# Kernel optimization log

Measured on AMD Instinct MI355X. Metric: run time of the kernel, lower is better.

The kernel has to match this reference:

```python
"""Hybrid chunk-causal streaming-encoder trunk: DEPTH layers, each with parallel head groups.

Inputs: x (BATCH, SEQ, D_MODEL) float32, mem (BATCH, N_MEM, D_MODEL) float32, and per-layer
parameters stacked on a leading DEPTH axis. Output: (BATCH, SEQ, D_MODEL).
Per layer:
  x += 0.5 * SwiGLU_a(RMSNorm(x))                                  (macaron half-step, before mixing)
  h  = RMSNorm(x); one combined projection h @ W_in split into column groups for
       [retention | RG-LRU | GLA | HGRN2]; outputs concatenated -> W_out; x += that
  x += CrossAttn(RMSNorm(x), RMSNorm(mem))                          (4 heads, 256 memory tokens)
  x += 0.5 * SwiGLU_b(RMSNorm(x))                                  (macaron half-step, after mixing)
Final RMSNorm.
Chunk-causality (CHUNK frames): retention and GLA read their whole chunk plus all earlier frames;
RG-LRU and HGRN2 are strictly forward-in-time recurrences.
"""
import jax, jax.numpy as jnp
from jax import lax
import numpy as np

D_MODEL = 1024
BATCH = 16
SEQ = 4096
DEPTH = 4

CHUNK = 64
N_MEM = 256
N_GROUPS = 4
GROUP = D_MODEL // N_GROUPS
RET_HEADS = 4
RET_HD = GROUP // RET_HEADS
ROPE_BASE = 10000.0
LRU_WIDTH = GROUP
LRU_BLOCKS = 4
LRU_BD = LRU_WIDTH // LRU_BLOCKS
CONV_W = 4
LRU_C = 8.0
GLA_HEADS = 4
GLA_DK = GROUP // 2
GLA_DV = GROUP
GLA_RANK = 16
GLA_TAU = 16.0
HGRN_HEADS = 4
XA_HEADS = 4
XA_HD = D_MODEL // XA_HEADS
D_FF = 2816
EPS = 1e-6
IN_SPLITS = (GROUP, GROUP, GROUP, GROUP,
             LRU_WIDTH, LRU_WIDTH,
             GLA_DK, GLA_DK, GLA_DV, GLA_RANK, GLA_DV,
             GROUP, GROUP, GROUP, GROUP)
D_IN = 8 * GROUP + 2 * LRU_WIDTH + 2 * GLA_DK + 2 * GLA_DV + GLA_RANK


def rms_norm(x, g):
    xf = x.astype(jnp.float32)
    y = xf * lax.rsqrt(jnp.mean(xf * xf, axis=-1, keepdims=True) + EPS)
    return (y * g.astype(jnp.float32)).astype(x.dtype)


def head_norm(o):
    of = o.astype(jnp.float32)
    mu = jnp.mean(of, axis=-1, keepdims=True)
    var = jnp.mean(jnp.square(of - mu), axis=-1, keepdims=True)
    return ((of - mu) * lax.rsqrt(var + EPS)).astype(o.dtype)


def swiglu(x, w_gu, w_down):
    g, u = jnp.split(x @ w_gu, 2, axis=-1)
    return (jax.nn.silu(g) * u) @ w_down


def to_heads(t, n_heads):
    b, s, _ = t.shape
    return t.reshape(b, s, n_heads, -1).transpose(0, 2, 1, 3)


def from_heads(t):
    b, h, s, d = t.shape
    return t.transpose(0, 2, 1, 3).reshape(b, s, h * d)


def rope(t, cos, sin):
    t1, t2 = jnp.split(t, 2, axis=-1)
    return jnp.concatenate([t1 * cos - t2 * sin, t1 * sin + t2 * cos], axis=-1)


def chunk_gated_linear_attn(q, k, v, log_f, causal_in_chunk):
    """Chunkwise form of S_t = diag(f_t) S_{t-1} + k_t^T v_t, o_t = q_t S_t.
    q, k: (B,H,S,dk); v: (B,H,S,dv); log_f: (B,H,S,dk) <= 0.
    Inside a chunk, frames j,m interact with decay prod of f between them, exp(-|b_j - b_m|)
    (b = within-chunk cumulative log decay); if causal_in_chunk, only m <= j.
    Earlier chunks are read through the carried state. Returns (B,H,S,dv)."""
    b_, h_, s_, dk = q.shape
    dv = v.shape[-1]
    nc = s_ // CHUNK

    def to_chunks(t):
        return jnp.moveaxis(t.reshape(b_, h_, nc, CHUNK, t.shape[-1]), 2, 0)

    pos = jnp.arange(CHUNK)
    if causal_in_chunk:
        mask = pos[:, None] >= pos[None, :]
    else:
        mask = jnp.ones((CHUNK, CHUNK), dtype=bool)

    def step(state, inp):
        qc, kc, vc, gc = (t.astype(jnp.float32) for t in inp)
        cum = jnp.cumsum(gc, axis=2)
        decay = jnp.exp(-jnp.abs(cum[:, :, :, None, :] - cum[:, :, None, :, :]))
        decay = jnp.where(mask[None, None, :, :, None], decay, 0.0)
        scores = jnp.einsum("bhjd,bhmd,bhjmd->bhjm", qc, kc, decay)
        out = (jnp.einsum("bhjm,bhme->bhje", scores, vc)
               + jnp.einsum("bhjd,bhde->bhje", qc * jnp.exp(cum), state))
        last = cum[:, :, -1, :]
        state = (jnp.exp(last)[..., None] * state
                 + jnp.einsum("bhmd,bhme->bhde", kc * jnp.exp(last[:, :, None, :] - cum), vc))
        return state, out

    state0 = jnp.zeros((b_, h_, dk, dv), jnp.float32)
    _, out = lax.scan(step, state0, (to_chunks(q), to_chunks(k), to_chunks(v), to_chunks(log_f)))
    return jnp.moveaxis(out, 0, 2).reshape(b_, h_, s_, dv).astype(v.dtype)


def retention_group(q, k, v, g, cos, sin):
    qh = rope(to_heads(q, RET_HEADS), cos, sin)
    kh = rope(to_heads(k, RET_HEADS), cos, sin) * (RET_HD ** -0.5)
    vh = to_heads(v, RET_HEADS)
    log_gamma = jnp.log1p(-jnp.exp2(-5.0 - jnp.arange(RET_HEADS, dtype=jnp.float32)))
    log_f = jnp.broadcast_to(log_gamma[None, :, None, None], qh.shape)
    o = chunk_gated_linear_attn(qh, kh, vh, log_f, causal_in_chunk=False)
    return jax.nn.silu(g) * from_heads(head_norm(o))


def rglru_group(xb, gate, conv_w, conv_b, wa, ba, wx, bx, lam):
    b_, s_, w_ = xb.shape
    xc = lax.conv_general_dilated(xb, conv_w[:, None, :], window_strides=(1,),
                                  padding=[(CONV_W - 1, 0)],
                                  dimension_numbers=("NWC", "WIO", "NWC"),
                                  feature_group_count=w_) + conv_b
    xblk = xc.reshape(b_, s_, LRU_BLOCKS, LRU_BD)
    r = jax.nn.sigmoid(jnp.einsum("bsnd,nde->bsne", xblk, wa).reshape(b_, s_, w_) + ba)
    i = jax.nn.sigmoid(jnp.einsum("bsnd,nde->bsne", xblk, wx).reshape(b_, s_, w_) + bx)
    log_a = (LRU_C * r.astype(jnp.float32)) * jax.nn.log_sigmoid(lam.astype(jnp.float32))
    a = jnp.exp(log_a)
    u = jnp.sqrt(-jnp.expm1(2.0 * log_a)) * (i * xc).astype(jnp.float32)

    def combine(left, right):
        a1, b1 = left
        a2, b2 = right
        return a1 * a2, a2 * b1 + b2

    _, h = lax.associative_scan(combine, (a, u), axis=1)
    return h.astype(xb.dtype) * jax.nn.gelu(gate)


def gla_group(q, k, v, a_lr, g, w_a2, b_a):
    qh = to_heads(q, GLA_HEADS) * ((GLA_DK // GLA_HEADS) ** -0.5)
    kh = to_heads(k, GLA_HEADS)
    vh = to_heads(v, GLA_HEADS)
    a_pre = (a_lr @ w_a2 + b_a).astype(jnp.float32)
    log_f = to_heads(jax.nn.log_sigmoid(a_pre) / GLA_TAU, GLA_HEADS)
    o = chunk_gated_linear_attn(qh, kh, vh, log_f, causal_in_chunk=False)
    return jax.nn.silu(g) * from_heads(head_norm(o))


def hgrn2_group(q, f_pre, i, g, lb):
    fp = f_pre.astype(jnp.float32)
    lbf = lb.astype(jnp.float32)
    log_f = jnp.logaddexp(jnp.log(lbf), jnp.log1p(-lbf) + jax.nn.log_sigmoid(fp))
    k = ((1.0 - lbf) * jax.nn.sigmoid(-fp)).astype(q.dtype)
    qh = to_heads(jax.nn.silu(q), HGRN_HEADS)
    o = chunk_gated_linear_attn(qh, to_heads(k, HGRN_HEADS), to_heads(i, HGRN_HEADS),
                                to_heads(log_f, HGRN_HEADS), causal_in_chunk=True)
    return jax.nn.silu(g) * from_heads(head_norm(o))


def cross_attention(h, m, wq, wkv, wo):
    qh = to_heads(h @ wq, XA_HEADS)
    k, v = jnp.split(m @ wkv, 2, axis=-1)
    kh = to_heads(k, XA_HEADS)
    vh = to_heads(v, XA_HEADS)
    s = jnp.einsum("bhqd,bhkd->bhqk", qh, kh).astype(jnp.float32) * (XA_HD ** -0.5)
    p = jax.nn.softmax(s, axis=-1).astype(vh.dtype)
    return from_heads(jnp.einsum("bhqk,bhkd->bhqd", p, vh)) @ wo


def setup_inputs(seed: int = 0) -> dict:
    key = jax.random.key(seed)
    ks = iter(jax.random.split(key, 64))
    L = DEPTH

    def nrm(shape, fan_in):
        return jax.random.normal(next(ks), shape, jnp.float32) * (fan_in ** -0.5)

    def gain(shape):
        return 1.0 + 0.02 * jax.random.normal(next(ks), shape, jnp.float32)

    def small(shape):
        return 0.01 * jax.random.normal(next(ks), shape, jnp.float32)

    x = jax.random.normal(next(ks), (BATCH, SEQ, D_MODEL), jnp.float32)
    mem = jax.random.normal(next(ks), (BATCH, N_MEM, D_MODEL), jnp.float32)
    u = jax.random.uniform(next(ks), (L, LRU_WIDTH), jnp.float32, minval=0.9, maxval=0.999)
    s = u ** (1.0 / LRU_C)
    lru_lambda = jnp.log(s) - jnp.log1p(-s)
    return {
        "x": x,
        "mem": mem,
        "ffn1_norm": gain((L, D_MODEL)),
        "ffn1_w_gu": nrm((L, D_MODEL, 2 * D_FF), D_MODEL),
        "ffn1_w_down": nrm((L, D_FF, D_MODEL), D_FF),
        "mix_norm": gain((L, D_MODEL)),
        "w_in": nrm((L, D_MODEL, D_IN), D_MODEL),
        "w_out": nrm((L, N_GROUPS * GROUP, D_MODEL), N_GROUPS * GROUP),
        "lru_conv_w": nrm((L, CONV_W, LRU_WIDTH), CONV_W),
        "lru_conv_b": small((L, LRU_WIDTH)),
        "lru_wa": nrm((L, LRU_BLOCKS, LRU_BD, LRU_BD), LRU_BD),
        "lru_ba": small((L, LRU_WIDTH)),
        "lru_wx": nrm((L, LRU_BLOCKS, LRU_BD, LRU_BD), LRU_BD),
        "lru_bx": small((L, LRU_WIDTH)),
        "lru_lambda": lru_lambda,
        "gla_w_a2": nrm((L, GLA_RANK, GLA_DK), GLA_RANK),
        "gla_b_a": small((L, GLA_DK)),
        "hgrn_lb_logits": 0.1 * jax.random.normal(next(ks), (L, GROUP), jnp.float32),
        "xattn_norm": gain((L, D_MODEL)),
        "mem_norm": gain((L, D_MODEL)),
        "xattn_wq": nrm((L, D_MODEL, D_MODEL), D_MODEL),
        "xattn_wkv": nrm((L, D_MODEL, 2 * D_MODEL), D_MODEL),
        "xattn_wo": nrm((L, D_MODEL, D_MODEL), D_MODEL),
        "ffn2_norm": gain((L, D_MODEL)),
        "ffn2_w_gu": nrm((L, D_MODEL, 2 * D_FF), D_MODEL),
        "ffn2_w_down": nrm((L, D_FF, D_MODEL), D_FF),
        "final_norm": gain((D_MODEL,)),
    }


def reference(x, mem, ffn1_norm, ffn1_w_gu, ffn1_w_down, mix_norm, w_in, w_out,
              lru_conv_w, lru_conv_b, lru_wa, lru_ba, lru_wx, lru_bx, lru_lambda,
              gla_w_a2, gla_b_a, hgrn_lb_logits, xattn_norm, mem_norm,
              xattn_wq, xattn_wkv, xattn_wo, ffn2_norm, ffn2_w_gu, ffn2_w_down, final_norm):
    seq = x.shape[1]
    inv_freq = ROPE_BASE ** (-jnp.arange(RET_HD // 2, dtype=jnp.float32) / (RET_HD // 2))
    ang = jnp.arange(seq, dtype=jnp.float32)[:, None] * inv_freq[None, :]
    cos = jnp.cos(ang).astype(x.dtype)
    sin = jnp.sin(ang).astype(x.dtype)
    lb_cum = jnp.cumsum(jax.nn.softmax(hgrn_lb_logits.astype(jnp.float32), axis=0), axis=0)
    lb_all = lb_cum - lb_cum[0:1]
    split_at = [int(c) for c in np.cumsum(IN_SPLITS)[:-1]]

    for l in range(DEPTH):
        x = x + 0.5 * swiglu(rms_norm(x, ffn1_norm[l]), ffn1_w_gu[l], ffn1_w_down[l])
        h = rms_norm(x, mix_norm[l])
        (rq, rk, rv, rg, lx, lg, gq, gk, gv, ga, gg, hq, hf, hi, hg) = jnp.split(h @ w_in[l], split_at, axis=-1)
        y = jnp.concatenate([
            retention_group(rq, rk, rv, rg, cos, sin),
            rglru_group(lx, lg, lru_conv_w[l], lru_conv_b[l], lru_wa[l], lru_ba[l],
                        lru_wx[l], lru_bx[l], lru_lambda[l]),
            gla_group(gq, gk, gv, ga, gg, gla_w_a2[l], gla_b_a[l]),
            hgrn2_group(hq, hf, hi, hg, lb_all[l]),
        ], axis=-1)
        x = x + y @ w_out[l]
        x = x + cross_attention(rms_norm(x, xattn_norm[l]), rms_norm(mem, mem_norm[l]),
                                xattn_wq[l], xattn_wkv[l], xattn_wo[l])
        x = x + 0.5 * swiglu(rms_norm(x, ffn2_norm[l]), ffn2_w_gu[l], ffn2_w_down[l])
    return rms_norm(x, final_norm)
```

## Files before the change

### kernel.hip

```cpp
#include <hip/hip_runtime.h>
#include <hip/hip_cooperative_groups.h>
#include <cstdio>
#include <cstdint>
#include <cmath>
namespace cg = cooperative_groups;

#ifndef REP_MIX
#define REP_MIX 1
#endif
#ifndef REP_NORM
#define REP_NORM 1
#endif
#ifndef MK_ONE_LAUNCH
#define MK_ONE_LAUNCH 1
#endif

#define LAS __attribute__((address_space(3)))
typedef unsigned short bf16_t;
typedef short bf16x8 __attribute__((ext_vector_type(8)));
typedef float f32x4 __attribute__((ext_vector_type(4)));
typedef unsigned u32x4 __attribute__((ext_vector_type(4)));
typedef unsigned u32x2 __attribute__((ext_vector_type(2)));

constexpr int TT = 65536, DM = 1024, FF = 2816, DIN = 3344, DINP = 3584, NL = 4, SEQ = 4096;
constexpr float EPS = 1e-6f;
constexpr size_t MiB = 1u << 20;
constexpr size_t WS_ROPE = 1 * MiB;
constexpr size_t WS_W = 2 * MiB, LAYER_W = 50 * MiB;
constexpr size_t W_GU1 = 0, W_D1 = 11 * MiB, W_IN = W_D1 + 5632 * 1024, W_OUT = W_IN + 7 * MiB, W_Q = W_OUT + 2 * MiB, W_KV = W_Q + 2 * MiB,
                 W_O = W_KV + 4 * MiB, W_GU2 = W_O + 2 * MiB, W_D2 = W_GU2 + 11 * MiB;
static_assert(W_D2 + 5632 * 1024 == LAYER_W, "weight map");
constexpr size_t WS_MEMN = 202 * MiB;
constexpr size_t WS_KV = 234 * MiB;
constexpr size_t WS_HN = 298 * MiB;
constexpr size_t WS_PROJ = 426 * MiB;
constexpr size_t WS_XM = WS_PROJ + 128 * MiB;
constexpr size_t WS_XN = WS_PROJ + 160 * MiB;
constexpr size_t WS_END = 874 * MiB;

struct Params {
    const float* in[27];
    float* out; unsigned char* ws;
    float inv_freq[32];
    int lo, hi;
};


constexpr int LDS_BYTES = 147456;
constexpr int PARAM_OFF = LDS_BYTES - 1024;
struct Ctx {
    LAS unsigned char* lds;
    __device__ __forceinline__ unsigned long long q(int i) const { const LAS unsigned* pw = (const LAS unsigned*)(lds + PARAM_OFF) + 2 * i;
        const unsigned lo = __builtin_amdgcn_readfirstlane(pw[0]), hi = __builtin_amdgcn_readfirstlane(pw[1]); return ((unsigned long long)hi << 32) | lo; }
    __device__ __forceinline__ const float* in(int i) const { return (const float*)q(i); }
    __device__ __forceinline__ float* out() const { return (float*)q(27); }
    __device__ __forceinline__ unsigned char* ws() const { return (unsigned char*)q(28); }
    __device__ __forceinline__ float invf(int d) const { return ((const LAS float*)(lds + PARAM_OFF))[58 + d]; }
    __device__ __forceinline__ int lo() const { return __builtin_amdgcn_readfirstlane(((const LAS int*)(lds + PARAM_OFF))[90]); }
    __device__ __forceinline__ int hi() const { return __builtin_amdgcn_readfirstlane(((const LAS int*)(lds + PARAM_OFF))[91]); }
};
static_assert(sizeof(Params) == 368, "Params layout");

__device__ __forceinline__ int opaque_tid() { int t = threadIdx.x; asm volatile("" : "+v"(t)); return t; }
__device__ __forceinline__ unsigned f2bf(float f) { unsigned u = __float_as_uint(f); return (u + 0x7fffu + ((u >> 16) & 1u)) >> 16; }
__device__ __forceinline__ unsigned pk2(float lo, float hi) { return f2bf(lo) | (f2bf(hi) << 16); }
__device__ __forceinline__ float bflo(unsigned w) { return __uint_as_float(w << 16); }
__device__ __forceinline__ float bfhi(unsigned w) { return __uint_as_float(w & 0xffff0000u); }
__device__ __forceinline__ float sigmoidf_(float x) { return 1.0f / (1.0f + __expf(-x)); }
__device__ __forceinline__ float siluf_(float x) { return x / (1.0f + __expf(-x)); }
__device__ __forceinline__ float wave_sum(float v) {
#pragma unroll
    for (int o = 1; o < 64; o <<= 1) v += __shfl_xor(v, o);
    return v;
}

namespace pg8 {
constexpr int BM = 256, BK = 64, HALF = 128, HTB = HALF * BK * 2, STAGE_BYTES = 8 * HTB, NXCD = 8, WGM = 8;
__host__ __device__ __forceinline__ int lds_byte(int r, int c) { const int st = (r >> 4) * 2 + (c >> 5), rr = r & 15, cc = c & 31, ob = rr * 64 + cc * 2; return st * 1024 + (ob ^ (((ob >> 9) & 1) << 5)); }
__host__ __device__ __forceinline__ void stage_rc(int b, int& R, int& C) { const int st = b / 1024, sb = b % 1024, swz = sb ^ (((sb >> 9) & 1) << 5); R = (st >> 1) * 16 + swz / 64; C = (st & 1) * 32 + (swz % 64) / 2; }
__host__ __device__ __forceinline__ int perm32(int rho) { const int n = rho >> 4, i = rho & 15; return 8 * (i >> 2) + 4 * n + (i & 3); }

struct Unit { size_t offA, offB, offC; };
struct Gemm { const char* A; const char* Bt; int lda, ldb, K; };

struct Sched {
    int kind, nM, nN, nwg, G, c, ldc, cw;
    size_t tA, tB, bB;
    __device__ __forceinline__ bool next(int i, Unit& u) const {
        const long L = (long)i * G + c; if (L >= nwg) return false;
        if (kind <= 1) {
            int wgid = (int)L; { const int q = nwg / NXCD, r = nwg % NXCD, xcd = wgid % NXCD, off = wgid / NXCD; wgid = (xcd < r ? xcd * (q + 1) : r * (q + 1) + (xcd - r) * q) + off; }
            const int nig = WGM * nN, gid = wgid / nig, fm = gid * WGM, gsz = (nM - fm) < WGM ? (nM - fm) : WGM;
            const int pm = fm + ((wgid % nig) % gsz), pn = (wgid % nig) / gsz;
            u.offA = (size_t)pm * tA; u.offB = (size_t)pn * tB + (kind == 1 ? (size_t)(pm >> 4) * bB : (size_t)0); u.offC = (size_t)pm * 256 * ldc + (size_t)pn * cw;
        } else if (kind == 2) {
            const int ll = (int)L >> 7, r = (int)L & 127, pm = r >> 3, pn = r & 7;
            u.offA = (size_t)ll * (4096 * 1024 * 2) + (size_t)pm * tA; u.offB = (size_t)ll * LAYER_W + (size_t)pn * tB; u.offC = (size_t)ll * (4096 * 2048) + (size_t)pm * 256 * 2048 + (size_t)pn * 256;
        } else if (kind == 3) {
            const int z = (int)L >> 2, pn = (int)L & 3, b = z >> 2, h = z & 3;
            u.offA = ((size_t)(b * 256) * 2048 + h * 256) * 2; u.offB = ((size_t)pn * 256 * 1024 + h * 256) * 2; u.offC = (size_t)b * 1024 * 1024 + (size_t)(h * 256) * 1024 + pn * 256;
        } else {
            const int z = (int)L >> 2, pm = (int)L & 3, b = z >> 2, h = z & 3;
            u.offA = ((size_t)pm * 256 * 1024 + h * 256) * 2; u.offB = ((size_t)(b * 256) * 2048 + 1024 + h * 256) * 2; u.offC = (size_t)b * 1024 * 1024 + (size_t)(pm * 256) * 1024 + h * 256;
        }
        return true;
    }
};

__device__ __forceinline__ unsigned cvt_pk_bf16(float lo, float hi) { unsigned r; asm volatile("v_cvt_pk_bf16_f32 %0, %1, %2" : "=v"(r) : "v"(lo), "v"(hi)); return r; }

struct EpiBf16 {
    static constexpr bool PERM = true;
    bf16_t* O; int ldc; float sc;
    __device__ __forceinline__ void operator()(const f32x4 (&acc)[2][2][4][2], const Unit& u, int wr, int wc, int fr, int fq) const {
        bf16_t* base = O + u.offC + (size_t)(wr * 64 + fr) * ldc + wc * 32 + 8 * fq;
#pragma unroll
        for (int ai = 0; ai < 2; ++ai)
#pragma unroll
            for (int m = 0; m < 4; ++m) { bf16_t* rowp = base + (size_t)(ai * HALF + m * 16) * ldc;
#pragma unroll
                for (int bj = 0; bj < 2; ++bj) { const f32x4 v0 = acc[ai][bj][m][0] * sc, v1 = acc[ai][bj][m][1] * sc;
                    u32x4 w; w.x = cvt_pk_bf16(v0[0], v0[1]); w.y = cvt_pk_bf16(v0[2], v0[3]); w.z = cvt_pk_bf16(v1[0], v1[1]); w.w = cvt_pk_bf16(v1[2], v1[3]);
                    *(u32x4*)(rowp + bj * HALF) = w; } }
    }
};
struct EpiSwi {
    static constexpr bool PERM = true;
    bf16_t* O; int ldc;
    __device__ __forceinline__ void operator()(const f32x4 (&acc)[2][2][4][2], const Unit& u, int wr, int wc, int fr, int fq) const {
        bf16_t* base = O + u.offC + (size_t)(wr * 64 + fr) * ldc + wc * 32 + 8 * fq;
#pragma unroll
        for (int ai = 0; ai < 2; ++ai)
#pragma unroll
            for (int m = 0; m < 4; ++m) { bf16_t* rowp = base + (size_t)(ai * HALF + m * 16) * ldc;
                float r[8];
#pragma unroll
                for (int n = 0; n < 2; ++n)
#pragma unroll
                    for (int e = 0; e < 4; ++e) { const float g = acc[ai][0][m][n][e], up = acc[ai][1][m][n][e]; r[n * 4 + e] = g * __builtin_amdgcn_rcpf(1.0f + __expf(-g)) * up; }
                u32x4 w; w.x = cvt_pk_bf16(r[0], r[1]); w.y = cvt_pk_bf16(r[2], r[3]); w.z = cvt_pk_bf16(r[4], r[5]); w.w = cvt_pk_bf16(r[6], r[7]);
                *(u32x4*)rowp = w; }
    }
};
struct EpiRes {
    static constexpr bool PERM = false;
    float* X; float sc;
    __device__ __forceinline__ void operator()(const f32x4 (&acc)[2][2][4][2], const Unit& u, int wr, int wc, int fr, int fq) const {
        float* base = X + u.offC + (size_t)(wr * 64 + fr) * 1024 + wc * 32 + 4 * fq;
#pragma unroll
        for (int ai = 0; ai < 2; ++ai)
#pragma unroll
            for (int m = 0; m < 4; ++m) { float* rowp = base + (size_t)(ai * HALF + m * 16) * 1024;
#pragma unroll
                for (int bj = 0; bj < 2; ++bj)
#pragma unroll
                    for (int n = 0; n < 2; ++n) { f32x4* q = (f32x4*)(rowp + bj * HALF + n * 16); *q = *q + acc[ai][bj][m][n] * sc; } }
    }
};

template <class Epi>
__device__ __forceinline__ void gemm_phase(LAS unsigned char* lds, const Gemm g, const Sched& S, const Epi& E) {
// ... 361 lines not shown
                st4bf(QN, row, db, q[4 * gq] * e2[0], q[4 * gq + 1] * e2[1], q[4 * gq + 2] * e2[2], q[4 * gq + 3] * e2[3]);
                st4bf(KP, row, db, k[4 * gq] * e1[0], k[4 * gq + 1] * e1[1], k[4 * gq + 2] * e1[2], k[4 * gq + 3] * e1[3]); } }
        if (w >= 4 && (w - 4) < DK / 16) { const int dd = 16 * (w - 4) + 4 * quad; const f32x4 rf = *(const LAS f32x4*)(RF + dd);
            const float x0 = __expf(rf[0]), x1 = __expf(rf[1]), x2 = __expf(rf[2]), x3 = __expf(rf[3]);
#pragma unroll
            for (int et = 0; et < 4; ++et) st4bf(STT, 16 * et + l15, dd, x0 * S[et][0], x1 * S[et][1], x2 * S[et][2], x3 * S[et][3]); }
        LBAR();
        {
            const int j0 = 16 * (w >> 1);
            bf16x8 bqp[KS], bqn[KS];
#pragma unroll
            for (int ks = 0; ks < KS; ++ks) { bqp[ks] = ldfrag(QP, j0, 32 * ks, lane); if constexpr (!CAUSAL) bqn[ks] = ldfrag(QN, j0, 32 * ks, lane); else bqn[ks] = bqp[ks]; }
#pragma unroll
            for (int tc = 0; tc < 2; ++tc) { const int m0 = 16 * (2 * (w & 1) + tc);
                f32x4 lo = (f32x4){0.f, 0.f, 0.f, 0.f}, up = lo;
#pragma unroll
                for (int ks = 0; ks < KS; ++ks) { lo = MFMA16(ldfrag(KN, m0, 32 * ks, lane), bqp[ks], lo);
                    if constexpr (!CAUSAL) up = MFMA16(ldfrag(KP, m0, 32 * ks, lane), bqn[ks], up); }
                const int j = j0 + l15, m = m0 + 4 * quad;
                float v[4];
#pragma unroll
                for (int i = 0; i < 4; ++i) v[i] = (m + i <= j) ? lo[i] : (CAUSAL ? 0.f : up[i]);
                st4bf(SC, j, m, v[0], v[1], v[2], v[3]); }
        }
        LBAR();
        if (w < 4) {
            const int j0 = 16 * w;
            bf16x8 bsc[2], bq[KS];
            bsc[0] = ldfrag(SC, j0, 0, lane); bsc[1] = ldfrag(SC, j0, 32, lane);
#pragma unroll
            for (int ks = 0; ks < KS; ++ks) bq[ks] = ldfrag(QP, j0, 32 * ks, lane);
            f32x4 o[4];
#pragma unroll
            for (int et = 0; et < 4; ++et) { f32x4 a = (f32x4){0.f, 0.f, 0.f, 0.f};
                a = MFMA16(ldfrag(VT, 16 * et, 0, lane), bsc[0], a); a = MFMA16(ldfrag(VT, 16 * et, 32, lane), bsc[1], a);
#pragma unroll
                for (int ks = 0; ks < KS; ++ks) a = MFMA16(ldfrag(STT, 16 * et, 32 * ks, lane), bq[ks], a);
                o[et] = a; }
            float s = 0.f;
#pragma unroll
            for (int et = 0; et < 4; ++et) s += (o[et][0] + o[et][1]) + (o[et][2] + o[et][3]);
            s += __shfl_xor(s, 16); s += __shfl_xor(s, 32);
            const float mu = s * (1.0f / 64.0f);
            float qv = 0.f;
#pragma unroll
            for (int et = 0; et < 4; ++et) { o[et] = o[et] - mu; qv += (o[et][0] * o[et][0] + o[et][1] * o[et][1]) + (o[et][2] * o[et][2] + o[et][3] * o[et][3]); }
            qv += __shfl_xor(qv, 16); qv += __shfl_xor(qv, 32);
            const float rstd = rsqrtf(qv * (1.0f / 64.0f) + EPS);
            bf16_t* yr = Y + (size_t)(t0 + j0 + l15) * 1024 + YOFF + h * 64 + 4 * quad;
#pragma unroll
            for (int et = 0; et < 4; ++et) { const float g0 = bflo(gt[et].x), g1 = bfhi(gt[et].x), g2 = bflo(gt[et].y), g3 = bfhi(gt[et].y);
                u32x2 wv; wv.x = pk2(siluf_(g0) * o[et][0] * rstd, siluf_(g1) * o[et][1] * rstd); wv.y = pk2(siluf_(g2) * o[et][2] * rstd, siluf_(g3) * o[et][3] * rstd);
                *(u32x2*)(yr + 16 * et) = wv; }
        } else if ((w - 4) < DK / 16) {
            const int d0 = 16 * (w - 4);
            const bf16x8 a0 = ldfrag(KNT, d0, 0, lane), a1 = ldfrag(KNT, d0, 32, lane);
            const f32x4 cl = *(const LAS f32x4*)(CL + d0 + 4 * quad), rf = *(const LAS f32x4*)(RF + d0 + 4 * quad);
            f32x4 ec, ef;
#pragma unroll
            for (int i = 0; i < 4; ++i) { ec[i] = __expf(cl[i]); ef[i] = __expf(cl[i] - rf[i]); }
#pragma unroll
            for (int et = 0; et < 4; ++et) { f32x4 a = (f32x4){0.f, 0.f, 0.f, 0.f};
                a = MFMA16(a0, ldfrag(VT, 16 * et, 0, lane), a); a = MFMA16(a1, ldfrag(VT, 16 * et, 32, lane), a);
                S[et] = ec * S[et] + ef * a; }
        }
    }
    LBAR();
}

constexpr int R_XB = 0, R_XCF = 17408, R_XCB = R_XCF + 64 * PQ * 4, R_WAT = R_XCB + ARRB, R_WXT = R_WAT + ARRB, R_AA = R_WXT + ARRB, R_UU = R_AA + 16384, R_CW = R_UU + 16384,
              R_CB = R_CW + 1024, R_BA = R_CB + 256, R_BX = R_BA + 256, R_LS = R_BX + 256, R_END = R_LS + 256;
static_assert(R_END <= PARAM_OFF, "lru LDS");

__device__ __forceinline__ void lru_chain(const Ctx p, int l, int b, int n, LAS unsigned char* lds) {
    const int tid = opaque_tid(), lane = tid & 63, w = __builtin_amdgcn_readfirstlane(tid >> 6), row = tid >> 3, cgp = tid & 7, quad = lane >> 4, l15 = lane & 15;
    LAS float* XB = (LAS float*)(lds + R_XB); LAS float* XCF = (LAS float*)(lds + R_XCF); LAS unsigned char* XCB = lds + R_XCB; LAS unsigned char* WAT = lds + R_WAT; LAS unsigned char* WXT = lds + R_WXT;
    LAS float* AA = (LAS float*)(lds + R_AA); LAS float* UU = (LAS float*)(lds + R_UU); LAS float* CW = (LAS float*)(lds + R_CW); LAS float* CB = (LAS float*)(lds + R_CB);
    LAS float* BAv = (LAS float*)(lds + R_BA); LAS float* BXv = (LAS float*)(lds + R_BX); LAS float* LS = (LAS float*)(lds + R_LS);
    const bf16_t* proj = (const bf16_t*)(p.ws() + WS_PROJ) + (size_t)b * SEQ * DINP;
    bf16_t* Y = (bf16_t*)(p.ws() + WS_HN) + (size_t)b * SEQ * 1024;
    LBAR();
    { const float* wa = p.in(10) + ((size_t)l * 4 + n) * 4096; const float* wx = p.in(12) + ((size_t)l * 4 + n) * 4096;
#pragma unroll
      for (int i = 0; i < 8; ++i) { const int idx = tid + 512 * i, d = idx >> 6, e = idx & 63; st1bf(WAT, e, d, wa[idx]); st1bf(WXT, e, d, wx[idx]); }
      if (tid < 256) CW[tid] = p.in(8)[(size_t)l * 1024 + (tid >> 6) * 256 + n * 64 + (tid & 63)];
      if (tid < 64) { const int ch = n * 64 + tid; CB[tid] = p.in(9)[(size_t)l * 256 + ch]; BAv[tid] = p.in(11)[(size_t)l * 256 + ch]; BXv[tid] = p.in(13)[(size_t)l * 256 + ch];
          const float lam = p.in(14)[(size_t)l * 256 + ch]; LS[tid] = -8.0f * (fmaxf(-lam, 0.f) + log1pf(expf(-fabsf(lam)))); }
      if (tid < 192) XB[tid] = 0.f; }
    float hreg = 0.f;
    u32x4 xr = *(const u32x4*)(proj + (size_t)row * DINP + 1024 + n * 64 + cgp * 8);
    for (int c = 0; c < 64; ++c) {
        LBAR();
        const int t0 = c * 64;
        const u32x4 gr = *(const u32x4*)(proj + (size_t)(t0 + row) * DINP + 1280 + n * 64 + cgp * 8);
        float xv[8]; unpack8(xr, xv);
#pragma unroll
        for (int i = 0; i < 8; ++i) XB[(row + 3) * 64 + cgp * 8 + i] = xv[i];
        if (c < 63) xr = *(const u32x4*)(proj + (size_t)(t0 + 64 + row) * DINP + 1024 + n * 64 + cgp * 8);
        LBAR();
        { float xc[8];
#pragma unroll
          for (int i = 0; i < 8; ++i) { const int ch = cgp * 8 + i;
              xc[i] = CB[ch] + CW[ch] * XB[row * 64 + ch] + CW[64 + ch] * XB[(row + 1) * 64 + ch] + CW[128 + ch] * XB[(row + 2) * 64 + ch] + CW[192 + ch] * XB[(row + 3) * 64 + ch]; }
          *(LAS f32x4*)(XCF + row * PQ + cgp * 8) = (f32x4){xc[0], xc[1], xc[2], xc[3]}; *(LAS f32x4*)(XCF + row * PQ + cgp * 8 + 4) = (f32x4){xc[4], xc[5], xc[6], xc[7]};
          u32x4 wv; wv.x = pk2(xc[0], xc[1]); wv.y = pk2(xc[2], xc[3]); wv.z = pk2(xc[4], xc[5]); wv.w = pk2(xc[6], xc[7]);
          *(LAS u32x4*)(XCB + ((row * PB + cgp * 8) << 1)) = wv; }
        LBAR();
        if (row >= 61) {
#pragma unroll
            for (int i = 0; i < 8; ++i) XB[(row - 61) * 64 + cgp * 8 + i] = xv[i]; }
        {
            const int tt = 16 * (w >> 1);
            const bf16x8 b0 = ldfrag(XCB, tt, 0, lane), b1 = ldfrag(XCB, tt, 32, lane);
#pragma unroll
            for (int tc = 0; tc < 2; ++tc) { const int e0 = 16 * (2 * (w & 1) + tc);
                f32x4 ar = (f32x4){0.f, 0.f, 0.f, 0.f}, ai = ar;
                ar = MFMA16(ldfrag(WAT, e0, 0, lane), b0, ar); ar = MFMA16(ldfrag(WAT, e0, 32, lane), b1, ar);
                ai = MFMA16(ldfrag(WXT, e0, 0, lane), b0, ai); ai = MFMA16(ldfrag(WXT, e0, 32, lane), b1, ai);
                const int t = tt + l15, e4 = e0 + 4 * quad;
                const f32x4 ba = *(const LAS f32x4*)(BAv + e4), bx = *(const LAS f32x4*)(BXv + e4), ls = *(const LAS f32x4*)(LS + e4), xc = *(const LAS f32x4*)(XCF + t * PQ + e4);
                f32x4 av, uv;
#pragma unroll
                for (int i = 0; i < 4; ++i) { const float r = sigmoidf_(ar[i] + ba[i]), ig = sigmoidf_(ai[i] + bx[i]);
                    const float la = r * ls[i]; av[i] = __expf(la); uv[i] = sqrtf(-expm1f(2.0f * la)) * (ig * xc[i]); }
                *(LAS f32x4*)(AA + t * 64 + e4) = av; *(LAS f32x4*)(UU + t * 64 + e4) = uv; }
        }
        LBAR();
        if (tid < 64) {
#pragma unroll 16
            for (int t = 0; t < 64; ++t) { hreg = AA[t * 64 + tid] * hreg + UU[t * 64 + tid]; UU[t * 64 + tid] = hreg; } }
        LBAR();
        { float gv[8]; unpack8(gr, gv);
          float o[8];
#pragma unroll
          for (int i = 0; i < 8; ++i) { const float x = gv[i], z = 0.7978845608028654f * (x + 0.044715f * x * x * x);
              const float th = 1.0f - 2.0f / (1.0f + __expf(2.0f * z)); o[i] = UU[row * 64 + cgp * 8 + i] * 0.5f * x * (1.0f + th); }
          u32x4 wv; wv.x = pk2(o[0], o[1]); wv.y = pk2(o[2], o[3]); wv.z = pk2(o[4], o[5]); wv.w = pk2(o[6], o[7]);
          *(u32x4*)(Y + (size_t)(t0 + row) * 1024 + 256 + n * 64 + cgp * 8) = wv; }
    }
    LBAR();
}

__device__ __forceinline__ void phase_mix(const Ctx p, int l, LAS unsigned char* lds) {
    LAS unsigned char* sm = lds;
    for (int cid = blockIdx.x; cid < 256; cid += gridDim.x) {
        const int mixer = cid & 3, w = cid >> 2, b = w >> 2, h = w & 3;
        if (mixer == 0) gla_chain<0>(p, l, b, h, sm);
        else if (mixer == 1) lru_chain(p, l, b, h, sm);
        else if (mixer == 2) gla_chain<2>(p, l, b, h, sm);
        else gla_chain<3>(p, l, b, h, sm);
    }
}

enum { T_PREP = 0, T_NORM, T_GBF, T_GSWI, T_GRES, T_MIX, T_SOFTMAX, T_FINAL };
constexpr int NSTEPS = 2 + 16 * NL + 1;
__host__ __device__ __forceinline__ void decode_step(int st, int& type, int& l, int& sub, bool& sync) {
    sync = true; l = 0; sub = 0;
    if (st == 0) { type = T_PREP; return; }
    if (st == 1) { type = T_GBF; sub = 0; return; }
    if (st == NSTEPS - 1) { type = T_FINAL; return; }
    const int r = (st - 2) & 15; l = (st - 2) >> 4;
    switch (r) {
        case 0: type = T_NORM; sub = 0; break;
        case 1: type = T_GSWI; sub = 0; break;
        case 2: type = T_GRES; sub = 0; break;
        case 3: type = T_NORM; sub = 1; break;
        case 4: type = T_GBF; sub = 1; break;
        case 5: type = T_MIX; break;
        case 6: type = T_GRES; sub = 1; break;
        case 7: type = T_NORM; sub = 2; sync = false; break;
        case 8: type = T_GBF; sub = 2; sync = false; break;
        case 9: type = T_GBF; sub = 3; break;
        case 10: type = T_GBF; sub = 4; break;
        case 11: type = T_SOFTMAX; break;
        case 12: type = T_GRES; sub = 2; break;
        case 13: type = T_NORM; sub = 3; break;
        case 14: type = T_GSWI; sub = 1; break;
        default: type = T_GRES; sub = 3; break;
    }
}

__global__ void __launch_bounds__(512, 2) fwd_kernel(Params pk) {
    extern __shared__ __attribute__((aligned(16))) unsigned char lds_raw[];
    LAS unsigned char* lds = (LAS unsigned char*)lds_raw;
    { const unsigned* ka = (const unsigned*)__builtin_amdgcn_kernarg_segment_ptr();
      if (threadIdx.x < sizeof(Params) / 4) ((LAS unsigned*)(lds + PARAM_OFF))[threadIdx.x] = ka[threadIdx.x]; }
    __syncthreads();
    Ctx p; p.lds = lds;
    const int G = gridDim.x, c = blockIdx.x;
    const int st_hi = p.hi();
    for (int st = p.lo(); st < st_hi; ++st) {
        unsigned char* ws = p.ws();
        int type, l, sub; bool sync;
        decode_step(st, type, l, sub, sync);
        const char* wl = (const char*)(ws + WS_W + (size_t)l * LAYER_W);
        if (type == T_PREP) phase_prep(p, lds);
        else if (type == T_NORM) {
            const float* gain = (sub == 0 ? p.in(2) : sub == 1 ? p.in(5) : sub == 2 ? p.in(18) : p.in(23)) + (size_t)l * 1024;
            const bool first = (l == 0 && sub == 0);
            for (int rep = 0; rep < REP_NORM; ++rep) phase_norm(p, first ? p.in(0) : p.out(), gain, first ? p.out() : nullptr);
        } else if (type == T_GBF) {
            pg8::Gemm g; pg8::Sched S; pg8::EpiBf16 E; S.G = G; S.c = c; S.bB = 0; E.sc = 1.0f; S.nM = 1; S.nN = 1;
            if (sub == 0) { g = {(const char*)(ws + WS_MEMN), (const char*)(ws + WS_W + W_KV), 1024, 1024, 1024}; S.kind = 2; S.nwg = 512; S.tA = 256 * 1024 * 2; S.tB = 256 * 1024 * 2; S.ldc = 2048; S.cw = 256; E.O = (bf16_t*)(ws + WS_KV); E.ldc = 2048; }
            else if (sub == 1) { g = {(const char*)(ws + WS_HN), wl + W_IN, 1024, 1024, 1024}; S.kind = 0; S.nM = 256; S.nN = 14; S.nwg = 256 * 14; S.tA = 256 * 1024 * 2; S.tB = 256 * 1024 * 2; S.ldc = DINP; S.cw = 256; E.O = (bf16_t*)(ws + WS_PROJ); E.ldc = DINP; }
            else if (sub == 2) { g = {(const char*)(ws + WS_KV + (size_t)l * 4096 * 2048 * 2), wl + W_Q, 2048, 1024, 256}; S.kind = 3; S.nwg = 256; S.tA = 0; S.tB = 0; S.ldc = 1024; S.cw = 256; E.O = (bf16_t*)(ws + WS_XM); E.ldc = 1024; }
            else if (sub == 3) { g = {wl + W_O, (const char*)(ws + WS_KV + (size_t)l * 4096 * 2048 * 2), 1024, 2048, 256}; S.kind = 4; S.nwg = 256; S.tA = 0; S.tB = 0; S.ldc = 1024; S.cw = 256; E.O = (bf16_t*)(ws + WS_XN); E.ldc = 1024; }
            else { g = {(const char*)(ws + WS_HN), (const char*)(ws + WS_XM), 1024, 1024, 1024}; S.kind = 1; S.nM = 256; S.nN = 4; S.nwg = 1024; S.tA = 256 * 1024 * 2; S.tB = 256 * 1024 * 2; S.bB = (size_t)1024 * 1024 * 2; S.ldc = 1024; S.cw = 256; E.O = (bf16_t*)(ws + WS_PROJ); E.ldc = 1024; E.sc = 0.0625f; }
            pg8::gemm_phase<pg8::EpiBf16>(lds, g, S, E);
        } else if (type == T_GSWI) {
            pg8::Gemm g = {(const char*)(ws + WS_HN), wl + (sub == 0 ? W_GU1 : W_GU2), 1024, 1024, 1024};
            pg8::Sched S; S.kind = 0; S.nM = 256; S.nN = 22; S.nwg = 256 * 22; S.G = G; S.c = c; S.ldc = FF; S.cw = 128; S.tA = 256 * 1024 * 2; S.tB = 256 * 1024 * 2; S.bB = 0;
            pg8::EpiSwi E; E.O = (bf16_t*)(ws + WS_PROJ); E.ldc = FF;
            pg8::gemm_phase<pg8::EpiSwi>(lds, g, S, E);
        } else if (type == T_GRES) {
            pg8::Gemm g; pg8::Sched S; pg8::EpiRes E; S.kind = 0; S.nM = 256; S.nN = 4; S.nwg = 1024; S.G = G; S.c = c; S.ldc = 1024; S.cw = 256; S.bB = 0; E.X = p.out(); E.sc = 1.0f;
            if (sub == 0 || sub == 3) { g = {(const char*)(ws + WS_PROJ), wl + (sub == 0 ? W_D1 : W_D2), FF, FF, FF}; S.tA = (size_t)256 * FF * 2; S.tB = (size_t)256 * FF * 2; E.sc = 0.5f; }
            else if (sub == 1) { g = {(const char*)(ws + WS_HN), wl + W_OUT, 1024, 1024, 1024}; S.tA = 256 * 1024 * 2; S.tB = 256 * 1024 * 2; }
            else { g = {(const char*)(ws + WS_PROJ), (const char*)(ws + WS_XN), 1024, 1024, 1024}; S.kind = 1; S.tA = 256 * 1024 * 2; S.tB = 256 * 1024 * 2; S.bB = (size_t)1024 * 1024 * 2; }
            pg8::gemm_phase<pg8::EpiRes>(lds, g, S, E);
        } else if (type == T_MIX) { for (int rep = 0; rep < REP_MIX; ++rep) phase_mix(p, l, lds); }
        else if (type == T_SOFTMAX) phase_softmax(p);
        else phase_final(p);
        if (sync && st + 1 < st_hi) { cg::this_grid().sync(); }
    }
}

extern "C" void kernel_launch(void* const* d_in, const int* in_sizes, int n_in, void* d_out, int out_size, void* d_ws, size_t ws_size, hipStream_t stream) {
    static int grid = 0;
    if (grid == 0) {
        if (n_in != 27 || out_size != TT * DM || ws_size < WS_END) { fprintf(stderr, "kernel_launch: unexpected shapes (n_in %d out %d ws %zu)\n", n_in, out_size, ws_size); grid = -1; return; }
        int dev = 0, cus = 0, per_cu = 0;
        hipGetDevice(&dev); hipDeviceGetAttribute(&cus, hipDeviceAttributeMultiprocessorCount, dev);
        hipFuncSetAttribute((const void*)fwd_kernel, hipFuncAttributeMaxDynamicSharedMemorySize, LDS_BYTES);
        hipOccupancyMaxActiveBlocksPerMultiprocessor(&per_cu, (const void*)fwd_kernel, 512, LDS_BYTES);
        if (per_cu < 1) per_cu = 1;
        grid = cus * per_cu;
        (void)hipGetLastError();
    }
    if (grid < 0) return;
    Params p{};
    for (int i = 0; i < 27; ++i) p.in[i] = (const float*)d_in[i];
    p.out = (float*)d_out; p.ws = (unsigned char*)d_ws;
    for (int d = 0; d < 32; ++d) p.inv_freq[d] = powf(10000.0f, -(float)d / 32.0f);
#if MK_ONE_LAUNCH
    p.lo = 0; p.hi = NSTEPS;
    void* args[] = {&p};
    hipError_t e = hipLaunchCooperativeKernel((const void*)fwd_kernel, dim3(grid), dim3(512), args, LDS_BYTES, stream);
    if (e != hipSuccess) fprintf(stderr, "cooperative launch failed: %s (grid %d)\n", hipGetErrorString(e), grid);
#else
    int lo = 0;
    for (int st = 0; st < NSTEPS; ++st) {
        int type, l, sub; bool sync; decode_step(st, type, l, sub, sync);
        if (sync || st == NSTEPS - 1) { p.lo = lo; p.hi = st + 1; hipLaunchKernelGGL(fwd_kernel, dim3(grid), dim3(512), LDS_BYTES, stream, p); lo = st + 1; }
    }
#endif
}
```

Before: 17.60 ms.

## Replace cooperative grid sync with hierarchical per-XCD atomic barrier

Adds a two-level barrier: workgroups first arrive on a per-XCD counter, and the last arriver on each XCD then signals a top-level counter shared across XCDs. This is meant to cut the cost of cg::this_grid().sync() between the ~60 phases of the persistent kernel. The first sync still uses the cooperative grid sync, so the per-XCD counts are settled before they are used. The barrier state sits at the start of the workspace and is zeroed by a memset before each launch. It adds spin timeouts and relies on the workspace start not overlapping other data. REP_* macros for repeating phases are also added for profiling but default to 1.

```diff
diff --git a/kernel.hip b/kernel.hip
--- a/kernel.hip
+++ b/kernel.hip
@@ -7,6 +7,15 @@
 
 #ifndef REP_MIX
 #define REP_MIX 1
+#endif
+#ifndef REP_PREP
+#define REP_PREP 1
+#endif
+#ifndef REP_SYNC
+#define REP_SYNC 1
+#endif
+#ifndef REP_GSWI
+#define REP_GSWI 1
 #endif
 #ifndef REP_NORM
 #define REP_NORM 1
@@ -674,6 +683,68 @@
     }
 }
 
+
+#define XB_TMO      128
+#define XB_XCNT(j)  (256  + 64 * (j))
+#define XB_XSUB(j)  (1280 + 64 * (j))
+#define XB_XGEN(j)  (2304 + 64 * (j))
+#define XB_TOP      3328
+#define XB_TOPGEN   3392
+#define XCD_BAR_WORDS 3456
+#define XB_SPIN_CAP (1u << 22)
+__device__ __forceinline__ unsigned xb_ld(unsigned* p)              { return __hip_atomic_load(p, __ATOMIC_RELAXED, __HIP_MEMORY_SCOPE_AGENT); }
+__device__ __forceinline__ unsigned xb_add(unsigned* p, unsigned v) { return __hip_atomic_fetch_add(p, v, __ATOMIC_RELAXED, __HIP_MEMORY_SCOPE_AGENT); }
+__device__ __forceinline__ unsigned xb_xcc_id() { return (unsigned)__builtin_amdgcn_s_getreg((3 << 11) | 20) & 0xFu; }
+#define XB_SPIN(cond, bar) do { unsigned _sp = 0; while (cond) { __builtin_amdgcn_s_sleep(1); \
+    if ((++_sp & 255u) == 0u) { if (xb_ld(&(bar)[XB_TMO])) break; if (_sp > XB_SPIN_CAP) { atomicAdd(&(bar)[XB_TMO], 1u); break; } } } } while (0)
+struct XcdBarrier { unsigned* bar; unsigned x; volatile LAS unsigned* st; };
+__device__ __forceinline__ XcdBarrier xcd_barrier_post(unsigned* bar, volatile LAS unsigned* st) {
+    XcdBarrier b; b.bar = bar; b.x = xb_xcc_id(); b.st = st;
+    if (threadIdx.x == 0) (void)xb_add(&bar[XB_XCNT(b.x)], 1u);
+    return b;
+}
+__device__ __forceinline__ void xcd_barrier_complete(unsigned* bar, unsigned x, unsigned& nloc, unsigned& nx) {
+    const unsigned G = gridDim.x * gridDim.y * gridDim.z;
+    unsigned sum, cnt, mine, sp = 0u;
+    for (;;) {
+        sum = 0u; cnt = 0u; mine = 0u;
+#pragma unroll
+        for (unsigned j = 0; j < 16; ++j) { const unsigned c = xb_ld(&bar[XB_XCNT(j)]); sum += c; cnt += (c > 0u) ? 1u : 0u; mine = (j == x) ? c : mine; }
+        if (sum == G) break;
+        __builtin_amdgcn_s_sleep(1);
+        if ((++sp & 255u) == 0u) { if (xb_ld(&bar[XB_TMO])) break; if (sp > XB_SPIN_CAP) { atomicAdd(&bar[XB_TMO], 1u); break; } }
+    }
+    nloc = mine > 0u ? mine : 1u; nx = cnt > 0u ? cnt : 1u;
+}
+__device__ __forceinline__ void xcd_barrier(const XcdBarrier& b) {
+    asm volatile("s_waitcnt vmcnt(0)" ::: "memory");
+    __syncthreads();
+    if (threadIdx.x == 0) {
+        unsigned* bar = b.bar;
+        __builtin_amdgcn_s_waitcnt(0);
+        unsigned nloc = b.st[0], nx = b.st[1];
+        if (nloc == 0u) { xcd_barrier_complete(bar, b.x, nloc, nx); b.st[0] = nloc; b.st[1] = nx; }
+        const unsigned old = xb_add(&bar[XB_XSUB(b.x)], 1u);
+        const unsigned gen = old / nloc;
+        if (old + 1u == (gen + 1u) * nloc) {
+            __builtin_amdgcn_fence(__ATOMIC_RELEASE, "agent");
+            asm volatile("s_waitcnt vmcnt(0)" ::: "memory");
+            const unsigned og = xb_add(&bar[XB_TOP], 1u);
+            const unsigned tg = og / nx;
+            if (og + 1u == (tg + 1u) * nx) xb_add(&bar[XB_TOPGEN], 1u);
+            else XB_SPIN(xb_ld(&bar[XB_TOPGEN]) == tg, bar);
+            __builtin_amdgcn_fence(__ATOMIC_ACQUIRE, "agent");
+            xb_add(&bar[XB_XGEN(b.x)], 1u);
+            asm volatile("s_waitcnt vmcnt(0)" ::: "memory");
+        } else {
+            XB_SPIN(xb_ld(&bar[XB_XGEN(b.x)]) == gen, bar);
+            __builtin_amdgcn_fence(__ATOMIC_ACQUIRE, "agent");
+            asm volatile("s_waitcnt vmcnt(0)" ::: "memory");
+        }
+    }
+    __syncthreads();
+}
+
 enum { T_PREP = 0, T_NORM, T_GBF, T_GSWI, T_GRES, T_MIX, T_SOFTMAX, T_FINAL };
 constexpr int NSTEPS = 2 + 16 * NL + 1;
 __host__ __device__ __forceinline__ void decode_step(int st, int& type, int& l, int& sub, bool& sync) {
@@ -706,9 +777,13 @@
     extern __shared__ __attribute__((aligned(16))) unsigned char lds_raw[];
     LAS unsigned char* lds = (LAS unsigned char*)lds_raw;
     { const unsigned* ka = (const unsigned*)__builtin_amdgcn_kernarg_segment_ptr();
-      if (threadIdx.x < sizeof(Params) / 4) ((LAS unsigned*)(lds + PARAM_OFF))[threadIdx.x] = ka[threadIdx.x]; }
+      if (threadIdx.x < sizeof(Params) / 4) ((LAS unsigned*)(lds + PARAM_OFF))[threadIdx.x] = ka[threadIdx.x];
+      if (threadIdx.x < 2) ((LAS unsigned*)(lds + PARAM_OFF + 512))[threadIdx.x] = 0u; }
     __syncthreads();
     Ctx p; p.lds = lds;
+#if MK_ONE_LAUNCH
+    const XcdBarrier xbar = xcd_barrier_post((unsigned*)p.ws(), (volatile LAS unsigned*)(lds + PARAM_OFF + 512));
+#endif
     const int G = gridDim.x, c = blockIdx.x;
     const int st_hi = p.hi();
     for (int st = p.lo(); st < st_hi; ++st) {
@@ -716,7 +791,7 @@
         int type, l, sub; bool sync;
         decode_step(st, type, l, sub, sync);
         const char* wl = (const char*)(ws + WS_W + (size_t)l * LAYER_W);
-        if (type == T_PREP) phase_prep(p, lds);
+        if (type == T_PREP) { for (int rep = 0; rep < REP_PREP; ++rep) phase_prep(p, lds); }
         else if (type == T_NORM) {
             const float* gain = (sub == 0 ? p.in(2) : sub == 1 ? p.in(5) : sub == 2 ? p.in(18) : p.in(23)) + (size_t)l * 1024;
             const bool first = (l == 0 && sub == 0);
@@ -733,7 +808,7 @@
             pg8::Gemm g = {(const char*)(ws + WS_HN), wl + (sub == 0 ? W_GU1 : W_GU2), 1024, 1024, 1024};
             pg8::Sched S; S.kind = 0; S.nM = 256; S.nN = 22; S.nwg = 256 * 22; S.G = G; S.c = c; S.ldc = FF; S.cw = 128; S.tA = 256 * 1024 * 2; S.tB = 256 * 1024 * 2; S.bB = 0;
             pg8::EpiSwi E; E.O = (bf16_t*)(ws + WS_PROJ); E.ldc = FF;
-            pg8::gemm_phase<pg8::EpiSwi>(lds, g, S, E);
+            for (int rep = 0; rep < REP_GSWI; ++rep) pg8::gemm_phase<pg8::EpiSwi>(lds, g, S, E);
         } else if (type == T_GRES) {
             pg8::Gemm g; pg8::Sched S; pg8::EpiRes E; S.kind = 0; S.nM = 256; S.nN = 4; S.nwg = 1024; S.G = G; S.c = c; S.ldc = 1024; S.cw = 256; S.bB = 0; E.X = p.out(); E.sc = 1.0f;
             if (sub == 0 || sub == 3) { g = {(const char*)(ws + WS_PROJ), wl + (sub == 0 ? W_D1 : W_D2), FF, FF, FF}; S.tA = (size_t)256 * FF * 2; S.tB = (size_t)256 * FF * 2; E.sc = 0.5f; }
@@ -743,7 +818,11 @@
         } else if (type == T_MIX) { for (int rep = 0; rep < REP_MIX; ++rep) phase_mix(p, l, lds); }
         else if (type == T_SOFTMAX) phase_softmax(p);
         else phase_final(p);
-        if (sync && st + 1 < st_hi) { cg::this_grid().sync(); }
+        #if MK_ONE_LAUNCH
+        if (sync && st + 1 < st_hi) { for (int rep = 0; rep < REP_SYNC; ++rep) { if (st == 0) cg::this_grid().sync(); else xcd_barrier(xbar); } }
+#else
+        if (sync && st + 1 < st_hi) cg::this_grid().sync();
+#endif
     }
 }
 
@@ -765,6 +844,7 @@
     p.out = (float*)d_out; p.ws = (unsigned char*)d_ws;
     for (int d = 0; d < 32; ++d) p.inv_freq[d] = powf(10000.0f, -(float)d / 32.0f);
 #if MK_ONE_LAUNCH
+    (void)hipMemsetAsync(d_ws, 0, 65536, stream);
     p.lo = 0; p.hi = NSTEPS;
     void* args[] = {&p};
     hipError_t e = hipLaunchCooperativeKernel((const void*)fwd_kernel, dim3(grid), dim3(512), args, LDS_BYTES, stream);
```

New measurement: 16.78 ms. 1.05x faster.
